# Kernel optimization log

Hardware: AMD Instinct MI355X
Metric: run time of the kernel (lower is better)

Reference implementation:

```python
import jax, jax.numpy as jnp
from jax import lax
import numpy as np

D_MODEL = 1024
BATCH = 4
SEQ = 4096
DEPTH = 2

D_MIX = D_MODEL
NSA_HEADS = 8
NSA_KV_GROUPS = 2
NSA_HEAD_DIM = 64
NSA_REP = NSA_HEADS // NSA_KV_GROUPS
CMP_BLOCK = 32
CMP_STRIDE = 16
CMP_HIDDEN = 128
SEL_BLOCK = 64
SEL_TOPN = 16
WINDOW = 512
Q_BLOCK = 128
HG_HEADS = 4
HG_DK = 128
HG_DV = 128
HG_CHUNK = 64
D_FF = 2816
ROPE_THETA = 10000.0
EPS = 1e-6
NEG = -1e30

NSA_Q_COLS = NSA_HEADS * NSA_HEAD_DIM
NSA_KV_COLS = NSA_KV_GROUPS * NSA_HEAD_DIM
NSA_GATE_COLS = 3 * NSA_HEADS
HG_K_COLS = HG_HEADS * HG_DK
HG_V_COLS = HG_HEADS * HG_DV
N_IN = NSA_Q_COLS + 6 * NSA_KV_COLS + NSA_GATE_COLS + 2 * HG_K_COLS + 2 * HG_V_COLS


def rmsnorm(x, g):
    xf = x.astype(jnp.float32)
    y = xf * lax.rsqrt(jnp.mean(xf * xf, axis=-1, keepdims=True) + EPS) * g.astype(jnp.float32)
    return y.astype(x.dtype)


def swiglu(x, w_gate, w_up, w_down):
    return (jax.nn.silu(x @ w_gate) * (x @ w_up)) @ w_down


def rope_tables(seq, dim):
    inv = 1.0 / (ROPE_THETA ** (jnp.arange(0, dim, 2, dtype=jnp.float32) / dim))
    ang = jnp.arange(seq, dtype=jnp.float32)[:, None] * inv[None, :]
    ang = jnp.concatenate([ang, ang], axis=-1)
    return jnp.cos(ang), jnp.sin(ang)


def norm_rope(x, g, cos, sin):
    xf = x.astype(jnp.float32)
    xf = xf * lax.rsqrt(jnp.mean(xf * xf, axis=-1, keepdims=True) + EPS) * g.astype(jnp.float32)
    half = xf.shape[-1] // 2
    rot = jnp.concatenate([-xf[..., half:], xf[..., :half]], axis=-1)
    y = xf * cos[None, :, None, :] + rot * sin[None, :, None, :]
    return y.astype(x.dtype)


def compress(t, idx, pos, w1, w2):
    blk = t[:, idx] + pos[None, None, :, None, :].astype(t.dtype)
    h = jax.nn.gelu(jnp.einsum("bnlgd,lde->bnge", blk, w1))
    return jnp.einsum("bnge,ed->bngd", h, w2)


def nsa_group(q, k_cmp, v_cmp, k_sel, v_sel, k_win, v_win, gates, cos, sin,
              q_gain, k_gain, cmp_pos, cmp_w1, cmp_w2):
    B, S = q.shape[0], q.shape[1]
    G, R, dh = NSA_KV_GROUPS, NSA_REP, NSA_HEAD_DIM
    dt = q.dtype
    scale = dh ** -0.5
    q = norm_rope(q, q_gain, cos, sin)
    kc = norm_rope(k_cmp, k_gain[0], cos, sin)
    ks = norm_rope(k_sel, k_gain[1], cos, sin)
    kw = norm_rope(k_win, k_gain[2], cos, sin)

    ncb = (S - CMP_BLOCK) // CMP_STRIDE + 1
    idx = jnp.arange(ncb)[:, None] * CMP_STRIDE + jnp.arange(CMP_BLOCK)[None, :]
    kc_c = compress(kc, idx, cmp_pos[0], cmp_w1[0], cmp_w2[0])
    vc_c = compress(v_cmp, idx, cmp_pos[1], cmp_w1[1], cmp_w2[1])
    cmp_end = jnp.arange(ncb) * CMP_STRIDE + CMP_BLOCK - 1

    nsb = S // SEL_BLOCK
    n_sel = min(SEL_TOPN, nsb)
    ks_blk = ks.reshape(B, nsb, SEL_BLOCK, G, dh).transpose(0, 3, 1, 2, 4)
    vs_blk = v_sel.reshape(B, nsb, SEL_BLOCK, G, dh).transpose(0, 3, 1, 2, 4)
    ci = jnp.arange(ncb)[:, None]
    sj = jnp.arange(nsb)[None, :]
    overlap = ((ci * CMP_STRIDE <= sj * SEL_BLOCK + SEL_BLOCK - 1)
               & (ci * CMP_STRIDE + CMP_BLOCK - 1 >= sj * SEL_BLOCK)).astype(jnp.float32)

    kw_pad = jnp.pad(kw, ((0, 0), (WINDOW, 0), (0, 0), (0, 0)))
    vw_pad = jnp.pad(v_win, ((0, 0), (WINDOW, 0), (0, 0), (0, 0)))
    bi = jnp.arange(B)[:, None, None, None]
    gi = jnp.arange(G)[None, :, None, None]
    jblk = jnp.arange(nsb)

    def block_fn(bq):
        start = bq * Q_BLOCK
        t = start + jnp.arange(Q_BLOCK)
        qb = lax.dynamic_slice_in_dim(q, start, Q_BLOCK, axis=1).reshape(B, Q_BLOCK, G, R, dh)
        gb = lax.dynamic_slice_in_dim(gates, start, Q_BLOCK, axis=1).reshape(B, Q_BLOCK, G, R, 3)

        s1 = jnp.einsum("bqgrd,bngd->bgrqn", qb, kc_c).astype(jnp.float32) * scale
        m1 = cmp_end[None, :] <= t[:, None]
        p1 = jnp.where(m1, jax.nn.softmax(jnp.where(m1, s1, NEG), axis=-1), 0.0)
        o_c = jnp.einsum("bgrqn,bngd->bqgrd", p1.astype(dt), vc_c)

        imp = jnp.einsum("bgrqn,nj->bgqj", p1, overlap)
        cur = t // SEL_BLOCK
        forced = (jblk[None, :] == 0) | (jblk[None, :] == cur[:, None]) | (jblk[None, :] == cur[:, None] - 1)
        valid = jblk[None, :] * SEL_BLOCK <= t[:, None]
        imp = jnp.where(valid, jnp.where(forced, jnp.inf, imp), -jnp.inf)
        _, sel = lax.top_k(imp, n_sel)
        kg = ks_blk[bi, gi, sel]
        vg = vs_blk[bi, gi, sel]
        s2 = jnp.einsum("bqgrd,bgqnld->bgrqnl", qb, kg).astype(jnp.float32) * scale
        kpos = sel[..., None] * SEL_BLOCK + jnp.arange(SEL_BLOCK)
        m2 = (kpos <= t[None, None, :, None, None])[:, :, None]
        s2 = jnp.where(m2, s2, NEG)
        p2 = jax.nn.softmax(s2.reshape(s2.shape[:4] + (-1,)), axis=-1).reshape(s2.shape)
        o_s = jnp.einsum("bgrqnl,bgqnld->bqgrd", p2.astype(dt), vg)

        kwb = lax.dynamic_slice_in_dim(kw_pad, start, Q_BLOCK + WINDOW, axis=1)
        vwb = lax.dynamic_slice_in_dim(vw_pad, start, Q_BLOCK + WINDOW, axis=1)
        kp = start - WINDOW + jnp.arange(Q_BLOCK + WINDOW)
        diff = t[:, None] - kp[None, :]
        m3 = (diff >= 0) & (diff < WINDOW) & (kp[None, :] >= 0)
        s3 = jnp.einsum("bqgrd,bkgd->bgrqk", qb, kwb).astype(jnp.float32) * scale
        p3 = jax.nn.softmax(jnp.where(m3, s3, NEG), axis=-1)
        o_w = jnp.einsum("bgrqk,bkgd->bqgrd", p3.astype(dt), vwb)

        o = gb[..., 0:1] * o_c + gb[..., 1:2] * o_s + gb[..., 2:3] * o_w
        return o.reshape(B, Q_BLOCK, NSA_HEADS * dh)

    out = lax.map(block_fn, jnp.arange(S // Q_BLOCK))
    return out.transpose(1, 0, 2, 3).reshape(B, S, NSA_HEADS * dh)


def hgrn2_group(hq, hf, hi, hg, lb, out_gain):
    B, S = hq.shape[0], hq.shape[1]
    H, dk, dv, C = HG_HEADS, HG_DK, HG_DV, S // HG_CHUNK
    dt = hq.dtype
    q = jax.nn.silu(hq.astype(jnp.float32)).reshape(B, S, H, dk)
    f = lb[None, None] + (1.0 - lb[None, None]) * jax.nn.sigmoid(hf.astype(jnp.float32).reshape(B, S, H, dk))
    logf = jnp.log(jnp.maximum(f, 1e-30))
    k = 1.0 - f
    v = hi.astype(jnp.float32).reshape(B, S, H, dv)

    def to_chunks(a):
        return a.reshape(B, C, HG_CHUNK, H, a.shape[-1]).transpose(1, 0, 3, 2, 4)

    tri = jnp.tril(jnp.ones((HG_CHUNK, HG_CHUNK), dtype=bool))

    def step(state, xs):
        qc, kc, vc, lfc = xs
        b = jnp.cumsum(lfc, axis=-2)
        decay = jnp.exp(jnp.where(tri[:, :, None], b[..., :, None, :] - b[..., None, :, :], -jnp.inf))
        a = jnp.einsum("bhtk,bhtsk,bhsk->bhts", qc, decay, kc)
        o = jnp.einsum("bhts,bhsv->bhtv", a, vc) + jnp.einsum("bhtk,bhkv->bhtv", qc * jnp.exp(b), state)
        bl = b[..., -1:, :]
        state = jnp.exp(bl)[..., 0, :, None] * state + jnp.einsum("bhsk,bhsv->bhkv", kc * jnp.exp(bl - b), vc)
        return state, o

    s0 = jnp.zeros((B, H, dk, dv), jnp.float32)
    _, o = lax.scan(step, s0, (to_chunks(q), to_chunks(k), to_chunks(v), to_chunks(logf)))
    o = o.transpose(1, 0, 3, 2, 4).reshape(B, S, H, dv)
    o = o * lax.rsqrt(jnp.mean(o * o, axis=-1, keepdims=True) + EPS) * out_gain.astype(jnp.float32)
    o = o * jax.nn.silu(hg.astype(jnp.float32).reshape(B, S, H, dv))
    return o.reshape(B, S, H * dv).astype(dt)


def setup_inputs(seed: int = 0) -> dict:
    key = jax.random.key(seed)
    ks = jax.random.split(key, 20)
    L, D, F, dh = DEPTH, D_MODEL, D_FF, NSA_HEAD_DIM

    def nrm(k, shape, scale):
        return jax.random.normal(k, shape, jnp.float32) * scale

    def gain(k, shape):
        return 1.0 + 0.01 * jax.random.normal(k, shape, jnp.float32)

    return {
        "x": nrm(ks[0], (BATCH, SEQ, D), 1.0),
        "ffn1_norm": gain(ks[1], (L, D)),
        "ffn1_w_gate": nrm(ks[2], (L, D, F), D ** -0.5),
        "ffn1_w_up": nrm(ks[3], (L, D, F), D ** -0.5),
        "ffn1_w_down": nrm(ks[4], (L, F, D), F ** -0.5),
        "mix_norm": gain(ks[5], (L, D)),
        "w_in": nrm(ks[6], (L, D, N_IN), D ** -0.5),
        "q_norm": gain(ks[7], (L, dh)),
        "k_norm": gain(ks[8], (L, 3, dh)),
        "cmp_pos": nrm(ks[9], (L, 2, CMP_BLOCK, dh), 0.02),
        "cmp_w1": nrm(ks[10], (L, 2, CMP_BLOCK, dh, CMP_HIDDEN), (CMP_BLOCK * dh) ** -0.5),
        "cmp_w2": nrm(ks[11], (L, 2, CMP_HIDDEN, dh), CMP_HIDDEN ** -0.5),
        "hgrn_lb_logits": nrm(ks[12], (L, HG_HEADS * HG_DK), 0.5),
        "hgrn_out_norm": gain(ks[13], (L, HG_DV)),
        "w_out": nrm(ks[14], (L, D_MIX, D), D_MIX ** -0.5),
        "ffn2_norm": gain(ks[15], (L, D)),
        "ffn2_w_gate": nrm(ks[16], (L, D, F), D ** -0.5),
        "ffn2_w_up": nrm(ks[17], (L, D, F), D ** -0.5),
        "ffn2_w_down": nrm(ks[18], (L, F, D), F ** -0.5),
    }


def reference(x, ffn1_norm, ffn1_w_gate, ffn1_w_up, ffn1_w_down, mix_norm, w_in, q_norm, k_norm,
              cmp_pos, cmp_w1, cmp_w2, hgrn_lb_logits, hgrn_out_norm, w_out,
              ffn2_norm, ffn2_w_gate, ffn2_w_up, ffn2_w_down):
    B, S = x.shape[0], x.shape[1]
    cos, sin = rope_tables(S, NSA_HEAD_DIM)
    lb_sm = jax.nn.softmax(hgrn_lb_logits.astype(jnp.float32), axis=0)
    lb_all = jnp.cumsum(lb_sm, axis=0) - lb_sm[0:1]
    sizes = [NSA_Q_COLS] + [NSA_KV_COLS] * 6 + [NSA_GATE_COLS, HG_K_COLS, HG_K_COLS, HG_V_COLS, HG_V_COLS]
    offsets = [int(o) for o in np.cumsum(sizes)[:-1]]

    for l in range(DEPTH):
        x = x + 0.5 * swiglu(rmsnorm(x, ffn1_norm[l]), ffn1_w_gate[l], ffn1_w_up[l], ffn1_w_down[l])
        h = rmsnorm(x, mix_norm[l])
        proj = h @ w_in[l]
        (q, kc, vc, ksl, vsl, kw, vw, gts, hq, hf, hi, hg) = jnp.split(proj, offsets, axis=-1)
        kv = lambda a: a.reshape(B, S, NSA_KV_GROUPS, NSA_HEAD_DIM)
        gates = jax.nn.sigmoid(gts.astype(jnp.float32)).reshape(B, S, NSA_HEADS, 3).astype(x.dtype)
        o_nsa = nsa_group(q.reshape(B, S, NSA_HEADS, NSA_HEAD_DIM), kv(kc), kv(vc), kv(ksl), kv(vsl),
                          kv(kw), kv(vw), gates, cos, sin, q_norm[l], k_norm[l],
                          cmp_pos[l], cmp_w1[l], cmp_w2[l])
        o_hg = hgrn2_group(hq, hf, hi, hg, lb_all[l].reshape(HG_HEADS, HG_DK), hgrn_out_norm[l])
        x = x + jnp.concatenate([o_nsa, o_hg], axis=-1) @ w_out[l]
        x = x + 0.5 * swiglu(rmsnorm(x, ffn2_norm[l]), ffn2_w_gate[l], ffn2_w_up[l], ffn2_w_down[l])
    return x
```

## Files before the change

kernel.hip:

```cpp
#include <hip/hip_runtime.h>
#include <hip/hip_cooperative_groups.h>
#include <cstdio>
#include <cstdint>
namespace cg = cooperative_groups;

typedef unsigned short u16;
typedef unsigned long long u64;
typedef __attribute__((ext_vector_type(8))) short bf16x8;
typedef __attribute__((ext_vector_type(4))) float f32x4;
typedef float f32x2_t __attribute__((ext_vector_type(2)));
typedef __bf16 bf16x2_t __attribute__((ext_vector_type(2)));

constexpr int MT = 16384;
constexpr int SL = 4096;
constexpr int DM = 1024;
constexpr int DFF = 2816;
constexpr int NINP = 3456;
constexpr float EPSV = 1e-6f;
constexpr float SCL2 = 0.125f * 1.4426950408889634f;
constexpr float NEGB = -1e30f;
constexpr float MASKV = -3.0e38f;

constexpr size_t MiB = 1u << 20;
constexpr size_t OFF_CTL   = 0;
// ... 191 lines not shown
      case 1: type = 0; s0 = p.ffn1_wd + oFF; ldsrc = DM; K = DFF; NR = DM; dst = (u16*)(ws + OFF_WD1); break;
      case 2: type = 2; s0 = p.w_in + (size_t)l * DM * 3352; ldsrc = 3352; gain = p.mix_norm + l * DM; K = DM; NR = NINP; dst = (u16*)(ws + OFF_WIN); break;
      case 3: type = 0; s0 = p.w_out + (size_t)l * DM * DM; ldsrc = DM; K = DM; NR = DM; dst = (u16*)(ws + OFF_WOUT); break;
      case 4: type = 1; s0 = p.ffn2_wg + oFF; s1 = p.ffn2_wu + oFF; ldsrc = DFF; gain = p.ffn2_norm + l * DM; K = DM; NR = 2 * DFF; dst = (u16*)(ws + OFF_WGU2); break;
      case 5: type = 0; s0 = p.ffn2_wd + oFF; ldsrc = DM; K = DFF; NR = DM; dst = (u16*)(ws + OFF_WD2); break;
      case 6: case 7: { const int kv = mi - 6; type = 0; s0 = p.cmp_w1 + (size_t)(l * 2 + kv) * 2048 * 128; ldsrc = 128; K = 2048; NR = 128; dst = (u16*)(ws + OFF_CW1T) + (size_t)kv * 128 * 2048; } break;
      default: { const int kv = mi - 8; type = 0; s0 = p.cmp_w2 + (size_t)(l * 2 + kv) * 128 * 64; ldsrc = 64; K = 128; NR = 64; dst = (u16*)(ws + OFF_CW2T) + (size_t)kv * 64 * 128; } break;
    }
    conv_matrix(type, s0, s1, ldsrc, gain, K, NR, dst, lds, cur);
  }
  if (blockIdx.x < 16 && ohalf() == 0) {
    const int kv = otid() >> 7, e = otid() & 127;
    const float* pos = p.cmp_pos + (size_t)(l * 2 + kv) * 2048 + blockIdx.x * 128;
    const float* w1 = p.cmp_w1 + ((size_t)(l * 2 + kv) * 2048 + blockIdx.x * 128) * 128;
    float sacc = 0.f;
#pragma unroll 64
    for (int i = 0; i < 128; i++) sacc += pos[i] * w1[(size_t)i * 128 + e];
    ((float*)(ws + OFF_CBP))[blockIdx.x * 256 + kv * 128 + e] = sacc;
  }
}

__device__ void phase_init(const Params& p) {
  unsigned char* ws = p.ws;
  const int tid = ofull(), lane = tid & 63, wid = tid >> 6;
  const int gw = blockIdx.x * 8 + wid, nw = gridDim.x * 8;
  float* rowss = (float*)(ws + OFF_ROWSS);
  u16* xb = (u16*)(ws + OFF_XB);
  for (int m = gw; m < MT; m += 2 * nw) {
    const int m2 = m + nw;
    const float4* xr = (const float4*)(p.x + (size_t)m * DM);
    const float4* xr2 = (const float4*)(p.x + (size_t)m2 * DM);
    float4 va[4], vb[4];
#pragma unroll
    for (int i = 0; i < 4; i++) { va[i] = xr[lane + 64 * i]; vb[i] = xr2[lane + 64 * i]; }
    float ss = 0.f, ss2 = 0.f;
#pragma unroll
    for (int i = 0; i < 4; i++) {
      const float4 v = va[i], w_ = vb[i];
      *(uint2*)(xb + (size_t)m * DM + (lane + 64 * i) * 4) = pk4(v.x, v.y, v.z, v.w);
      *(uint2*)(xb + (size_t)m2 * DM + (lane + 64 * i) * 4) = pk4(w_.x, w_.y, w_.z, w_.w);
      ss += v.x * v.x + v.y * v.y + v.z * v.z + v.w * v.w;
      ss2 += w_.x * w_.x + w_.y * w_.y + w_.z * w_.z + w_.w * w_.w;
    }
#pragma unroll
    for (int o = 32; o > 0; o >>= 1) { ss += __shfl_xor(ss, o); ss2 += __shfl_xor(ss2, o); }
    if (lane < 16) {
      rowss[(size_t)m * 16 + lane] = (lane == 0) ? ss : 0.f;
      rowss[(size_t)m2 * 16 + lane] = (lane == 0) ? ss2 : 0.f;
    }
  }
  const int gt = blockIdx.x * 512 + tid, nt = gridDim.x * 512;
  float* ct = (float*)(ws + OFF_COS);
  float* st = (float*)(ws + OFF_SIN);
  for (int i = gt; i < SL * 32; i += nt) {
    int t = i >> 5, d = i & 31;
    float inv = 1.0f / powf(10000.0f, (float)(2 * d) / 64.0f);
    float ang = (float)t * inv;
    ct[i] = cosf(ang);
    st[i] = sinf(ang);
  }
  float* lb = (float*)(ws + OFF_LB);
  for (int i = gt; i < 512; i += nt) {
    float z0 = p.lb_logits[i], z1 = p.lb_logits[512 + i];
    float mx = fmaxf(z0, z1);
    float e0 = expf(z0 - mx), e1 = expf(z1 - mx);
    lb[i] = 0.f;
    lb[512 + i] = e1 / (e0 + e1);
  }
}

template <int OFF> __device__ __forceinline__ bf16x8 ldsr128(unsigned addr) {
  bf16x8 v;
  asm volatile("ds_read_b128 %0, %1 offset:%2" : "=v"(v) : "v"(addr), "n"(OFF));
  return v;
}
__device__ __forceinline__ void lds_wait8(bf16x8& a0, bf16x8& a1, bf16x8& a2, bf16x8& a3, bf16x8& b0, bf16x8& b1, bf16x8& b2, bf16x8& b3) {
  asm volatile("s_waitcnt lgkmcnt(0)" : "+v"(a0), "+v"(a1), "+v"(a2), "+v"(a3), "+v"(b0), "+v"(b1), "+v"(b2), "+v"(b3));
}
template <int OFF> __device__ __forceinline__ uint2 ldsr64(unsigned addr) {
  uint2 v;
  asm volatile("ds_read_b64 %0, %1 offset:%2" : "=v"(v) : "v"(addr), "n"(OFF));
  return v;
}
template <int OFF> __device__ __forceinline__ uint2 ldstr64(unsigned addr) {
  uint2 v;
  asm volatile("ds_read_b64_tr_b16 %0, %1 offset:%2" : "=v"(v) : "v"(addr), "n"(OFF));
  return v;
}
constexpr int SM_GEMM = 131072;

template <bool BIG, bool M4>
__device__ __forceinline__ void gemm_main8(const u16* __restrict__ A, int lda, const u16* __restrict__ Bt, int ldb, int K,
                                           u16* sm, f32x4 (&acc)[2][4][4]) {
  constexpr int STG = BIG ? 65536 : 49152;
  const int tid = ofull(), lane = tid & 63, wid = tid >> 6;
  const int wr = BIG ? (wid >> 2) : (wid >> 1), wc = BIG ? (wid & 3) : (wid & 1);
  const int lr = lane & 15, quad = lane >> 4;
  const int ldrow = tid >> 3, lc = (tid & 7) ^ (ldrow & 7);
  const u16* ap = A + (size_t)ldrow * lda + lc * 8;
  const u16* bp = Bt + (size_t)ldrow * ldb + lc * 8;
  unsigned char* smb = (unsigned char*)sm;
#define GEMM_ISSUE(stage, k0)                                                                                         \
  do {                                                                                                                \
    _Pragma("unroll") for (int i_ = 0; i_ < 4; i_++)                                                                  \
      __builtin_amdgcn_global_load_lds((const unsigned*)(ap + (size_t)i_ * 64 * lda + (k0)),                          \
                                       (unsigned*)(smb + (stage) * STG + (tid + 512 * i_) * 16), 16, 0, 0);           \
    _Pragma("unroll") for (int i_ = 0; i_ < (BIG ? 4 : 2); i_++)                                                      \
      __builtin_amdgcn_global_load_lds((const unsigned*)(bp + (size_t)i_ * 64 * ldb + (k0)),                          \
                                       (unsigned*)(smb + (stage) * STG + 32768 + (tid + 512 * i_) * 16), 16, 0, 0);   \
  } while (0)
  const unsigned smbase = (unsigned)(size_t)smb;
  const int nk = K >> 6;
  GEMM_ISSUE(0, 0);
#pragma unroll
  for (int h = 0; h < 2; h++)
#pragma unroll
    for (int mf = 0; mf < 4; mf++)
#pragma unroll
      for (int nf = 0; nf < 4; nf++) acc[h][mf][nf] = f32x4{0.f, 0.f, 0.f, 0.f};
  const int sw0 = (quad ^ (lr & 7)) * 16, sw1 = sw0 ^ 64;
  const int arow = (wr * (BIG ? 128 : 64) + lr) * 128, brow = 32768 + (wc * 64 + lr) * 128;
#pragma unroll 1
  for (int kt = 0; kt < nk; kt++) {
    asm volatile("s_waitcnt vmcnt(0)" ::: "memory");
    __builtin_amdgcn_s_barrier();
    __builtin_amdgcn_sched_barrier(0);
    const unsigned sb_ = smbase + (kt & 1) * STG;
    if (BIG) {
      const unsigned ca0 = sb_ + arow + sw0, cb0 = sb_ + brow + sw0, ca1 = sb_ + arow + sw1, cb1 = sb_ + brow + sw1;
      bf16x8 b0[4], b1[4], af[4], ag[4];
      b0[0] = ldsr128<0>(cb0); b0[1] = ldsr128<2048>(cb0); b0[2] = ldsr128<4096>(cb0); b0[3] = ldsr128<6144>(cb0);
      af[0] = ldsr128<0>(ca0); af[1] = ldsr128<2048>(ca0); af[2] = ldsr128<4096>(ca0); af[3] = ldsr128<6144>(ca0);
      if (kt + 1 < nk) GEMM_ISSUE((kt + 1) & 1, (kt + 1) * 64);
      asm volatile("s_waitcnt lgkmcnt(0)" : "+v"(af[0]), "+v"(af[1]), "+v"(af[2]), "+v"(af[3]), "+v"(b0[0]), "+v"(b0[1]), "+v"(b0[2]), "+v"(b0[3]));
      ag[0] = ldsr128<8192>(ca0); ag[1] = ldsr128<10240>(ca0); ag[2] = ldsr128<12288>(ca0); ag[3] = ldsr128<14336>(ca0);
      __builtin_amdgcn_s_setprio(1);
#pragma unroll
      for (int mf = 0; mf < 4; mf++)
#pragma unroll
        for (int nf = 0; nf < 4; nf++) acc[0][mf][nf] = M4 ? mfma16(af[mf], b0[nf], acc[0][mf][nf]) : mfma16(b0[nf], af[mf], acc[0][mf][nf]);
      __builtin_amdgcn_s_setprio(0);
      asm volatile("s_waitcnt lgkmcnt(0)" : "+v"(ag[0]), "+v"(ag[1]), "+v"(ag[2]), "+v"(ag[3]));
      b1[0] = ldsr128<0>(cb1); b1[1] = ldsr128<2048>(cb1); b1[2] = ldsr128<4096>(cb1); b1[3] = ldsr128<6144>(cb1);
      af[0] = ldsr128<0>(ca1); af[1] = ldsr128<2048>(ca1); af[2] = ldsr128<4096>(ca1); af[3] = ldsr128<6144>(ca1);
      __builtin_amdgcn_s_setprio(1);
#pragma unroll
      for (int mf = 0; mf < 4; mf++)
#pragma unroll
        for (int nf = 0; nf < 4; nf++) acc[1][mf][nf] = M4 ? mfma16(ag[mf], b0[nf], acc[1][mf][nf]) : mfma16(b0[nf], ag[mf], acc[1][mf][nf]);
      __builtin_amdgcn_s_setprio(0);
      asm volatile("s_waitcnt lgkmcnt(0)" : "+v"(af[0]), "+v"(af[1]), "+v"(af[2]), "+v"(af[3]), "+v"(b1[0]), "+v"(b1[1]), "+v"(b1[2]), "+v"(b1[3]));
      ag[0] = ldsr128<8192>(ca1); ag[1] = ldsr128<10240>(ca1); ag[2] = ldsr128<12288>(ca1); ag[3] = ldsr128<14336>(ca1);
      __builtin_amdgcn_s_setprio(1);
#pragma unroll
      for (int mf = 0; mf < 4; mf++)
#pragma unroll
        for (int nf = 0; nf < 4; nf++) acc[0][mf][nf] = M4 ? mfma16(af[mf], b1[nf], acc[0][mf][nf]) : mfma16(b1[nf], af[mf], acc[0][mf][nf]);
      __builtin_amdgcn_s_setprio(0);
      asm volatile("s_waitcnt lgkmcnt(0)" : "+v"(ag[0]), "+v"(ag[1]), "+v"(ag[2]), "+v"(ag[3]));
      __builtin_amdgcn_s_setprio(1);
#pragma unroll
      for (int mf = 0; mf < 4; mf++)
#pragma unroll
        for (int nf = 0; nf < 4; nf++) acc[1][mf][nf] = M4 ? mfma16(ag[mf], b1[nf], acc[1][mf][nf]) : mfma16(b1[nf], ag[mf], acc[1][mf][nf]);
      __builtin_amdgcn_s_setprio(0);
    } else {
      const unsigned ca0 = sb_ + arow + sw0, cb0 = sb_ + brow + sw0, ca1 = sb_ + arow + sw1, cb1 = sb_ + brow + sw1;
      bf16x8 b0[4], a0[4], b1[4], a1[4];
      b0[0] = ldsr128<0>(cb0); b0[1] = ldsr128<2048>(cb0); b0[2] = ldsr128<4096>(cb0); b0[3] = ldsr128<6144>(cb0);
      a0[0] = ldsr128<0>(ca0); a0[1] = ldsr128<2048>(ca0); a0[2] = ldsr128<4096>(ca0); a0[3] = ldsr128<6144>(ca0);
      if (kt + 1 < nk) GEMM_ISSUE((kt + 1) & 1, (kt + 1) * 64);
// ... 576 lines not shown
  kf[0][0] = ldsr128<0>(ka0); kf[1][0] = ldsr128<2048>(ka0); kf[2][0] = ldsr128<4096>(ka0); kf[3][0] = ldsr128<6144>(ka0);
  kf[0][1] = ldsr128<0>(ka1); kf[1][1] = ldsr128<2048>(ka1); kf[2][1] = ldsr128<4096>(ka1); kf[3][1] = ldsr128<6144>(ka1);
  asm volatile("s_waitcnt lgkmcnt(0)"
               : "+v"(kf[0][0]), "+v"(kf[1][0]), "+v"(kf[2][0]), "+v"(kf[3][0]), "+v"(kf[0][1]), "+v"(kf[1][1]), "+v"(kf[2][1]), "+v"(kf[3][1]));
  f32x4 s[2][4];
  __builtin_amdgcn_s_setprio(1);
#pragma unroll
  for (int rg = 0; rg < 2; rg++)
#pragma unroll
    for (int f = 0; f < 4; f++) {
      s[rg][f] = mfma16(kf[f][0], qf[rg][0], f32x4{0.f, 0.f, 0.f, 0.f});
      s[rg][f] = mfma16(kf[f][1], qf[rg][1], s[rg][f]);
    }
  __builtin_amdgcn_s_setprio(0);
  const unsigned vbase = (unsigned)(size_t)lV + lr * 128 + (quad & 1) * 8;
  const unsigned va0 = vbase + (((quad >> 1)) ^ sw) * 16, va1 = vbase + ((2 + (quad >> 1)) ^ sw) * 16;
  const unsigned va2 = vbase + ((4 + (quad >> 1)) ^ sw) * 16, va3 = vbase + ((6 + (quad >> 1)) ^ sw) * 16;
  uint2 vl[4][2], vh[4][2];
  vl[0][0] = ldsr64<0>(va0); vh[0][0] = ldsr64<0>(va1); vl[0][1] = ldsr64<0>(va2); vh[0][1] = ldsr64<0>(va3);
  vl[1][0] = ldsr64<2048>(va0); vh[1][0] = ldsr64<2048>(va1); vl[1][1] = ldsr64<2048>(va2); vh[1][1] = ldsr64<2048>(va3);
  vl[2][0] = ldsr64<4096>(va0); vh[2][0] = ldsr64<4096>(va1); vl[2][1] = ldsr64<4096>(va2); vh[2][1] = ldsr64<4096>(va3);
  vl[3][0] = ldsr64<6144>(va0); vh[3][0] = ldsr64<6144>(va1); vl[3][1] = ldsr64<6144>(va2); vh[3][1] = ldsr64<6144>(va3);
  bf16x8 pf[2][2];
  bf16x8 vf[4][2];
#pragma unroll
  for (int rg = 0; rg < 2; rg++) {
    const int t = tq[rg];
    const bool rowok = win ? true : (((msk[rg] >> kb) & 1ull) != 0);
    const int tlo = win ? t - 511 : 0;
    float ps = 0.f;
    if (fast) {
#pragma unroll
      for (int f = 0; f < 4; f++)
#pragma unroll
        for (int j = 0; j < 4; j++) {
          const float pv = ex2(rowok ? s[rg][f][j] : -1000.f);
          s[rg][f][j] = pv;
          ps += pv;
        }
    } else {
#pragma unroll
      for (int f = 0; f < 4; f++)
#pragma unroll
        for (int j = 0; j < 4; j++) {
          const int key = kb * 64 + f * 16 + quad * 4 + j;
          const bool ok = rowok && (key <= t) && (key >= tlo);
          const float pv = ex2(ok ? s[rg][f][j] : -1000.f);
          s[rg][f][j] = pv;
          ps += pv;
        }
    }
    fs.l[rg] += ps;
#pragma unroll
    for (int gp = 0; gp < 2; gp++)
      pf[rg][gp] = mk8(pk4(s[rg][2 * gp][0], s[rg][2 * gp][1], s[rg][2 * gp][2], s[rg][2 * gp][3]),
                       pk4(s[rg][2 * gp + 1][0], s[rg][2 * gp + 1][1], s[rg][2 * gp + 1][2], s[rg][2 * gp + 1][3]));
    if (rg == 0) {
      asm volatile("s_waitcnt lgkmcnt(0)"
                   : "+v"(vl[0][0]), "+v"(vh[0][0]), "+v"(vl[0][1]), "+v"(vh[0][1]), "+v"(vl[1][0]), "+v"(vh[1][0]), "+v"(vl[1][1]), "+v"(vh[1][1]),
                     "+v"(vl[2][0]), "+v"(vh[2][0]), "+v"(vl[2][1]), "+v"(vh[2][1]), "+v"(vl[3][0]), "+v"(vh[3][0]), "+v"(vl[3][1]), "+v"(vh[3][1]));
#pragma unroll
      for (int df = 0; df < 4; df++)
#pragma unroll
        for (int gp = 0; gp < 2; gp++) vf[df][gp] = mk8(vl[df][gp], vh[df][gp]);
    }
    __builtin_amdgcn_s_setprio(1);
#pragma unroll
    for (int df = 0; df < 4; df++)
#pragma unroll
      for (int gp = 0; gp < 2; gp++) fs.O[rg][df] = mfma16(vf[df][gp], pf[rg][gp], fs.O[rg][df]);
    __builtin_amdgcn_s_setprio(0);
  }
}

__device__ __forceinline__ void flash_reset(FlashState& fs) {
#pragma unroll
  for (int rg = 0; rg < 2; rg++) {
    fs.m[rg] = NEGB; fs.l[rg] = 0.f;
#pragma unroll
    for (int df = 0; df < 4; df++) fs.O[rg][df] = f32x4{0.f, 0.f, 0.f, 0.f};
  }
}

__device__ __forceinline__ void flash_commit(FlashState& fs, const float* gates, u16* mix, int b, int head, const int (&tq)[2], int gi) {
  const int lane = threadIdx.x & 63, quad = lane >> 4;
#pragma unroll
  for (int rg = 0; rg < 2; rg++) {
    float lsum = fs.l[rg];
    lsum += __shfl_xor(lsum, 16);
    lsum += __shfl_xor(lsum, 32);
    const float gg = gates[((size_t)(b * SL + tq[rg])) * 24 + head * 3 + gi];
    const float sc = gg / lsum;
    u16* mp = mix + ((size_t)(b * SL + tq[rg])) * 1024 + head * 64 + quad * 4;
    uint2 pvv[4];
#pragma unroll
    for (int df = 0; df < 4; df++) pvv[df] = *(const uint2*)(mp + df * 16);
#pragma unroll
    for (int df = 0; df < 4; df++) {
      const uint2 pv = pvv[df];
      const float c0 = bf2f((u16)(pv.x & 0xffff)), c1 = bf2f((u16)(pv.x >> 16)), c2 = bf2f((u16)(pv.y & 0xffff)), c3 = bf2f((u16)(pv.y >> 16));
      *(uint2*)(mp + df * 16) = pk4(fs.O[rg][df][0] * sc + c0, fs.O[rg][df][1] * sc + c1, fs.O[rg][df][2] * sc + c2, fs.O[rg][df][3] * sc + c3);
    }
  }
}

__device__ void nsa_attn_item(const Params& p, int item, unsigned char* lds, volatile int* totx) {
  unsigned char* ws = p.ws;
  const int tid = otid(), lane = tid & 63, w = tid >> 6, lr = lane & 15, quad = lane >> 4;
  const int bg = item & 7, ti = item >> 3, t0 = ti * 32;
  const int b = bg >> 1, g = bg & 1, head = g * 4 + w;
  bf16x8 qf[2][2];
  int tq[2];
#pragma unroll
  for (int rg = 0; rg < 2; rg++) {
    tq[rg] = t0 + rg * 16 + lr;
    const u16* qp = (const u16*)(ws + OFF_Q) + ((size_t)(b * SL + tq[rg])) * 512 + head * 64 + quad * 8;
    qf[rg][0] = *(const bf16x8*)qp;
    qf[rg][1] = *(const bf16x8*)(qp + 32);
  }
  const u64* selp = (const u64*)(ws + OFF_SEL) + (size_t)bg * SL;
  u64 msk[2] = {selp[tq[0]], selp[tq[1]]};
  unsigned ulo = (unsigned)(msk[0] | msk[1]), uhi = (unsigned)((msk[0] | msk[1]) >> 32);
#pragma unroll
  for (int o = 1; o < 16; o <<= 1) { ulo |= __shfl_xor(ulo, o); uhi |= __shfl_xor(uhi, o); }
  ulo = __builtin_amdgcn_readfirstlane(ulo);
  uhi = __builtin_amdgcn_readfirstlane(uhi);
  u64 un = ((u64)uhi << 32) | ulo;
  const int nsel = __builtin_popcountll(un);
  const int wlo = t0 - 511 > 0 ? (t0 - 511) >> 6 : 0;
  const int whi = (t0 + 31) >> 6;
  const int total = nsel + (whi - wlo + 1);
  const u16* Ks = (const u16*)(ws + OFF_KS) + (size_t)bg * SL * 64;
  const u16* Vs = (const u16*)(ws + OFF_VST) + (size_t)bg * 64 * SL;
  const u16* Kw = (const u16*)(ws + OFF_KW) + (size_t)bg * SL * 64;
  const u16* Vw = (const u16*)(ws + OFF_VWT) + (size_t)bg * 64 * SL;
  const int drow = tid >> 3, dlc = (tid & 7) ^ ((drow >> 1) & 7);
#define ATT_ISSUE(stage, Kp, Vp, kb_)                                                                                  \
  do {                                                                                                                 \
    _Pragma("unroll") for (int i_ = 0; i_ < 2; i_++) {                                                                 \
      __builtin_amdgcn_global_load_lds((const unsigned*)((Kp) + ((size_t)((kb_) * 64 + drow + 32 * i_)) * 64 + dlc * 8), \
                                       (unsigned*)(lds + (stage) * 16384 + (tid + 256 * i_) * 16), 16, 0, 0);          \
      __builtin_amdgcn_global_load_lds((const unsigned*)((Vp) + (size_t)(drow + 32 * i_) * SL + (kb_) * 64 + dlc * 8), \
                                       (unsigned*)(lds + (stage) * 16384 + 8192 + (tid + 256 * i_) * 16), 16, 0, 0);   \
    }                                                                                                                  \
  } while (0)
  const int npairs = (total + 1) >> 1;
  {
    const int half_ = ohalf();
    if (tid == 0) totx[half_] = npairs;
    __syncthreads();
  }
  const int tmaxb = totx[0] > totx[1] ? totx[0] : totx[1];
  FlashState fs;
  const float* gp_ = (const float*)(ws + OFF_GATES);
  flash_reset(fs);
  u64 rem_i = un;
  int ii = 0;
#define ATT_ISSUE_NEXT(slot)                                                                 \
  do {                                                                                       \
    if (ii < total) {                                                                        \
      if (ii < nsel) { const int kb_ = __builtin_ctzll(rem_i); rem_i &= rem_i - 1; ATT_ISSUE(slot, Ks, Vs, kb_); } \
      else { const int kb_ = wlo + (ii - nsel); ATT_ISSUE(slot, Kw, Vw, kb_); }              \
      ii++;                                                                                  \
    }                                                                                        \
  } while (0)
  ATT_ISSUE_NEXT(0);
  ATT_ISSUE_NEXT(1);
  u64 rem_c = un;
#pragma unroll 1
  for (int pi = 0; pi < tmaxb; pi++) {
    asm volatile("s_waitcnt vmcnt(0)" ::: "memory");
    __builtin_amdgcn_s_barrier();
    __builtin_amdgcn_sched_barrier(0);
    if (pi >= npairs) continue;
    const int sbase = (pi & 1) * 2;
    ATT_ISSUE_NEXT((sbase ^ 2));
    ATT_ISSUE_NEXT((sbase ^ 2) + 1);
#pragma unroll 1
    for (int sub = 0; sub < 2; sub++) {
      const int i = 2 * pi + sub;
      if (i >= total) break;
      int kb_cur;
      if (i < nsel) { kb_cur = __builtin_ctzll(rem_c); rem_c &= rem_c - 1; }
      else kb_cur = wlo + (i - nsel);
      if (i == nsel) {
        flash_commit(fs, gp_, (u16*)(ws + OFF_MIX), b, head, tq, 1);
        flash_reset(fs);
      }
      const unsigned char* lK = lds + (sbase + sub) * 16384;
      const bool winb = i >= nsel;
      const bool fast = winb ? ((kb_cur * 64 >= t0 + 31 - 511) && (kb_cur * 64 + 63 <= t0)) : (kb_cur < (t0 >> 6));
      flash_block(fs, qf, lK, lK + 8192, kb_cur, winb, fast, tq, msk);
    }
  }
#undef ATT_ISSUE_NEXT
  flash_commit(fs, gp_, (u16*)(ws + OFF_MIX), b, head, tq, 2);
  __syncthreads();
#undef ATT_ISSUE
}

__device__ void hgrn_u_item(const Params& p, int item) {
  unsigned char* ws = p.ws;
  const int tid_ = otid(); const int lane = tid_ & 63, w = tid_ >> 6, lr = lane & 15, quad = lane >> 4;
  const int bh = item >> 6, c = item & 63, b = bh >> 2, h = bh & 3;
  const size_t tokb = (size_t)b * SL + c * 64;
  const u16* ktT = (const u16*)(ws + OFF_KTT);
  const u16* vhT = (const u16*)(ws + OFF_VHT);
  f32x4 acc[2][8];
#pragma unroll
  for (int i = 0; i < 2; i++)
#pragma unroll
    for (int d = 0; d < 8; d++) acc[i][d] = f32x4{0.f, 0.f, 0.f, 0.f};
#pragma unroll
  for (int ks = 0; ks < 2; ks++) {
    bf16x8 a[2];
#pragma unroll
    for (int i = 0; i < 2; i++) a[i] = *(const bf16x8*)(ktT + (size_t)(h * 128 + (2 * w + i) * 16 + lr) * MT + tokb + ks * 32 + quad * 8);
#pragma unroll
    for (int d = 0; d < 8; d++) {
      const bf16x8 bv = *(const bf16x8*)(vhT + (size_t)(h * 128 + d * 16 + lr) * MT + tokb + ks * 32 + quad * 8);
#pragma unroll
      for (int i = 0; i < 2; i++) acc[i][d] = mfma16(a[i], bv, acc[i][d]);
    }
  }
  u16* US = (u16*)p.out;
#pragma unroll
  for (int i = 0; i < 2; i++)
#pragma unroll
    for (int d = 0; d < 8; d++)
      *(uint2*)(US + ((size_t)(bh * 64 + c) * 128 + d * 16 + lr) * 128 + (2 * w + i) * 16 + quad * 4) =
          pk4(acc[i][d][0], acc[i][d][1], acc[i][d][2], acc[i][d][3]);
}

__device__ void hgrn_scan_item(const Params& p, int item) {
  unsigned char* ws = p.ws;
  const int gidx = item * 256 + otid();
  const int bh = gidx >> 13, dv = (gidx >> 6) & 127, dk = (gidx & 63) * 2, b = bh >> 2, h = bh & 3;
  unsigned* up = (unsigned*)((u16*)p.out + ((size_t)bh * 64 * 128 + dv) * 128 + dk);
  const size_t foff = (size_t)(b * 64) * 512 + h * 128 + dk;
  const float* pem = (const float*)(ws + OFF_CVEM) + foff;
  const float* pdl = (const float*)(ws + OFF_CVDL) + foff;
  const float* pe1 = (const float*)(ws + OFF_CVE1) + foff;
  float S0 = 0.f, S1 = 0.f;
  unsigned ua[8], ub[8];
  float2 ema[8], dla[8], e1a[8], emb[8], dlb[8], e1b[8];
#pragma unroll
  for (int i = 0; i < 8; i++) {
    ua[i] = up[(size_t)i * 8192];
    ema[i] = *(const float2*)(pem + i * 512); dla[i] = *(const float2*)(pdl + i * 512); e1a[i] = *(const float2*)(pe1 + i * 512);
  }
#pragma unroll 1
  for (int g = 0; g < 8; g++) {
    if (g < 7) {
#pragma unroll
      for (int i = 0; i < 8; i++) {
        const int c = (g + 1) * 8 + i;
        ub[i] = up[(size_t)c * 8192];
        emb[i] = *(const float2*)(pem + c * 512); dlb[i] = *(const float2*)(pdl + c * 512); e1b[i] = *(const float2*)(pe1 + c * 512);
      }
    }
#pragma unroll
    for (int i = 0; i < 8; i++) {
      const int c = g * 8 + i;
      const float u0 = bf2f((u16)(ua[i] & 0xffff)), u1 = bf2f((u16)(ua[i] >> 16));
      up[(size_t)c * 8192] = pk2(ema[i].x * S0, ema[i].y * S1);
      S0 = dla[i].x * S0 + e1a[i].x * u0;
      S1 = dla[i].y * S1 + e1a[i].y * u1;
    }
#pragma unroll
    for (int i = 0; i < 8; i++) { ua[i] = ub[i]; ema[i] = emb[i]; dla[i] = dlb[i]; e1a[i] = e1b[i]; }
  }
}

__device__ void hgrn_out_item(const Params& p, int l, int item, u16* lds) {
  unsigned char* ws = p.ws;
  const int tid = otid(), lane = tid & 63, w = tid >> 6, lr = lane & 15, quad = lane >> 4;
  const int bh = item >> 6, c = item & 63, b = bh >> 2, h = bh & 3;
  const size_t tokb = (size_t)b * SL + c * 64;
  const u16* qtT = (const u16*)(ws + OFF_QTT);
  const u16* ktT = (const u16*)(ws + OFF_KTT);
  u16* lq = lds;
  u16* lk = lds + 128 * 68;
  uint4 vqa[4], vka[4];
#pragma unroll
  for (int i = 0; i < 4; i++) {
    const int cid = tid + 256 * i, row = cid >> 3, c8 = (cid & 7) * 8;
    vqa[i] = *(const uint4*)(qtT + (size_t)(h * 128 + row) * MT + tokb + c8);
    vka[i] = *(const uint4*)(ktT + (size_t)(h * 128 + row) * MT + tokb + c8);
  }
#pragma unroll
  for (int i = 0; i < 4; i++) {
    const int cid = tid + 256 * i, row = cid >> 3, c8 = (cid & 7) * 8;
    unsigned* dq = (unsigned*)(lq + row * 68 + c8);
    unsigned* dk = (unsigned*)(lk + row * 68 + c8);
    dq[0] = vqa[i].x; dq[1] = vqa[i].y; dq[2] = vqa[i].z; dq[3] = vqa[i].w;
    dk[0] = vka[i].x; dk[1] = vka[i].y; dk[2] = vka[i].z; dk[3] = vka[i].w;
  }
  __syncthreads();
  const unsigned trq = (unsigned)(size_t)lq + ((quad * 8 + (lr >> 2)) * 68 + 16 * w + 4 * (lr & 3)) * 2;
  bf16x8 qB[4];
  {
    uint2 a0 = ldstr64<0>(trq), b0 = ldstr64<544>(trq), a1 = ldstr64<4352>(trq), b1 = ldstr64<4352 + 544>(trq);
    uint2 a2 = ldstr64<8704>(trq), b2 = ldstr64<8704 + 544>(trq), a3 = ldstr64<13056>(trq), b3 = ldstr64<13056 + 544>(trq);
    asm volatile("s_waitcnt lgkmcnt(0)" : "+v"(a0), "+v"(b0), "+v"(a1), "+v"(b1), "+v"(a2), "+v"(b2), "+v"(a3), "+v"(b3));
    qB[0] = mk8(a0, b0); qB[1] = mk8(a1, b1); qB[2] = mk8(a2, b2); qB[3] = mk8(a3, b3);
  }
  const unsigned trk = (unsigned)(size_t)lk + ((quad * 8 + (lr >> 2)) * 68 + 4 * (lr & 3)) * 2;
  f32x4 D1[4];
#pragma unroll
  for (int sf = 0; sf < 4; sf++) {
    D1[sf] = f32x4{0.f, 0.f, 0.f, 0.f};
    if (sf <= w) {
      {
        const unsigned ak = trk + sf * 32;
        uint2 a0 = ldstr64<0>(ak), b0 = ldstr64<544>(ak), a1 = ldstr64<4352>(ak), b1 = ldstr64<4352 + 544>(ak);
        uint2 a2 = ldstr64<8704>(ak), b2 = ldstr64<8704 + 544>(ak), a3 = ldstr64<13056>(ak), b3 = ldstr64<13056 + 544>(ak);
        asm volatile("s_waitcnt lgkmcnt(0)" : "+v"(a0), "+v"(b0), "+v"(a1), "+v"(b1), "+v"(a2), "+v"(b2), "+v"(a3), "+v"(b3));
        D1[sf] = mfma16(mk8(a0, b0), qB[0], D1[sf]);
        D1[sf] = mfma16(mk8(a1, b1), qB[1], D1[sf]);
        D1[sf] = mfma16(mk8(a2, b2), qB[2], D1[sf]);
        D1[sf] = mfma16(mk8(a3, b3), qB[3], D1[sf]);
      }
    }
    const int tt = 16 * w + lr;
#pragma unroll
    for (int j = 0; j < 4; j++) {
      const int s_ = sf * 16 + quad * 4 + j;
      if (s_ > tt) D1[sf][j] = 0.f;
    }
  }
  bf16x8 pB[2];
#pragma unroll
  for (int gp = 0; gp < 2; gp++)
    pB[gp] = mk8(pk4(D1[2 * gp][0], D1[2 * gp][1], D1[2 * gp][2], D1[2 * gp][3]),
                 pk4(D1[2 * gp + 1][0], D1[2 * gp + 1][1], D1[2 * gp + 1][2], D1[2 * gp + 1][3]));
  const u16* vhT = (const u16*)(ws + OFF_VHT);
  const u16* US = (const u16*)p.out;
  f32x4 o[8];
#pragma unroll
  for (int d = 0; d < 8; d++) {
    o[d] = f32x4{0.f, 0.f, 0.f, 0.f};
    const u16* vp = vhT + (size_t)(h * 128 + d * 16 + lr) * MT + tokb + quad * 4;
#pragma unroll
    for (int gp = 0; gp < 2; gp++) {
      if (gp * 2 <= w) {
        const bf16x8 vf = mk8(*(const uint2*)(vp + gp * 32), *(const uint2*)(vp + gp * 32 + 16));
        o[d] = mfma16(vf, pB[gp], o[d]);
      }
    }
    const u16* sp = US + ((size_t)(bh * 64 + c) * 128 + d * 16 + lr) * 128 + quad * 8;
#pragma unroll
    for (int ks = 0; ks < 4; ks++) o[d] = mfma16(*(const bf16x8*)(sp + ks * 32), qB[ks], o[d]);
    if (d & 1) __builtin_amdgcn_sched_barrier(0);
  }
  float ss = 0.f;
#pragma unroll
  for (int d = 0; d < 8; d++)
#pragma unroll
    for (int j = 0; j < 4; j++) ss += o[d][j] * o[d][j];
  ss += __shfl_xor(ss, 16);
  ss += __shfl_xor(ss, 32);
  const float r = rsqrtf(ss * (1.f / 128.f) + EPSV);
  const size_t m = tokb + 16 * w + lr;
  const u16* hgp = (const u16*)(ws + OFF_HG) + m * 512 + h * 128 + quad * 4;
  const float* og = p.out_norm + l * 128 + quad * 4;
  u16* mp = (u16*)(ws + OFF_MIX) + m * 1024 + 512 + h * 128 + quad * 4;
  uint2 hvv[8];
#pragma unroll
  for (int d = 0; d < 8; d++) hvv[d] = *(const uint2*)(hgp + d * 16);
#pragma unroll
  for (int d = 0; d < 8; d++) {
    const uint2 hv = hvv[d];
    const float4 g4 = *(const float4*)(og + d * 16);
    const float h0 = bf2f((u16)(hv.x & 0xffff)), h1 = bf2f((u16)(hv.x >> 16)), h2 = bf2f((u16)(hv.y & 0xffff)), h3 = bf2f((u16)(hv.y >> 16));
    *(uint2*)(mp + d * 16) = pk4(o[d][0] * r * g4.x * siluf_(h0), o[d][1] * r * g4.y * siluf_(h1),
                                 o[d][2] * r * g4.z * siluf_(h2), o[d][3] * r * g4.w * siluf_(h3));
  }
  __syncthreads();
}

__global__ void __launch_bounds__(512, 2) fwd_mega(Params p) {
  __shared__ __attribute__((aligned(16))) unsigned char smem[2 * 73728 + 1024];
  __shared__ unsigned xbst[2];
  __shared__ int totx[2];
  unsigned char* ws = p.ws;
  XcdBarrier gb;
  gb.bar = (unsigned*)(ws + OFF_CTL); gb.x = xb_xcc_id(); gb.st = xbst;
  if (threadIdx.x == 0) { xbst[0] = 0u; xbst[1] = 0u; (void)xb_add(&gb.bar[XB_XCNT(gb.x)], 1u); }
  __syncthreads();
  if (p.never) cg::this_grid().sync();
  const int half = ohalf();
  const int G = gridDim.x * 2, bid = blockIdx.x * 2 + half;
  unsigned char* hsm = smem + half * 73728;
  float* rowss = (float*)(ws + OFF_ROWSS);
  u16* xb = (u16*)(ws + OFF_XB);
  u16* Hb = (u16*)(ws + OFF_H);
  u16* mix = (u16*)(ws + OFF_MIX);

  phase_init(p);
#pragma unroll 1
  for (int l = 0; l < 2; l++) {
    phase_convert(p, l, (float*)smem);
    grid_bar(gb);
    phase_gemm(p, l, G_UP, xb, DM, (const u16*)(ws + OFF_WGU1), DM, DM, 22, rowss + (size_t)(3 * l) * MT * 16, nullptr, 0.f, Hb, (u16*)smem);
// ... 67 lines not shown
```

Measured before the change: 2.358 ms.

## Hoist NSA mix read-modify-write into registers; replace transpose LDS reads with scalar gathers

```diff
diff --git a/kernel.hip b/kernel.hip
--- a/kernel.hip
+++ b/kernel.hip
@@ -297,11 +297,6 @@
   asm volatile("ds_read_b64 %0, %1 offset:%2" : "=v"(v) : "v"(addr), "n"(OFF));
   return v;
 }
-template <int OFF> __device__ __forceinline__ uint2 ldstr64(unsigned addr) {
-  uint2 v;
-  asm volatile("ds_read_b64_tr_b16 %0, %1 offset:%2" : "=v"(v) : "v"(addr), "n"(OFF));
-  return v;
-}
 constexpr int SM_GEMM = 131072;
 
 template <bool BIG, bool M4>
@@ -1044,8 +1039,7 @@
   }
 }
 
-__device__ __forceinline__ void flash_commit(FlashState& fs, const float* gates, u16* mix, int b, int head, const int (&tq)[2], int gi) {
-  const int lane = threadIdx.x & 63, quad = lane >> 4;
+__device__ __forceinline__ void flash_fold(FlashState& fs, const float* gates, int b, int head, const int (&tq)[2], int gi, uint2 (&pvv)[2][4]) {
 #pragma unroll
   for (int rg = 0; rg < 2; rg++) {
     float lsum = fs.l[rg];
@@ -1053,15 +1047,11 @@
     lsum += __shfl_xor(lsum, 32);
     const float gg = gates[((size_t)(b * SL + tq[rg])) * 24 + head * 3 + gi];
     const float sc = gg / lsum;
-    u16* mp = mix + ((size_t)(b * SL + tq[rg])) * 1024 + head * 64 + quad * 4;
-    uint2 pvv[4];
-#pragma unroll
-    for (int df = 0; df < 4; df++) pvv[df] = *(const uint2*)(mp + df * 16);
 #pragma unroll
     for (int df = 0; df < 4; df++) {
-      const uint2 pv = pvv[df];
+      const uint2 pv = pvv[rg][df];
       const float c0 = bf2f((u16)(pv.x & 0xffff)), c1 = bf2f((u16)(pv.x >> 16)), c2 = bf2f((u16)(pv.y & 0xffff)), c3 = bf2f((u16)(pv.y >> 16));
-      *(uint2*)(mp + df * 16) = pk4(fs.O[rg][df][0] * sc + c0, fs.O[rg][df][1] * sc + c1, fs.O[rg][df][2] * sc + c2, fs.O[rg][df][3] * sc + c3);
+      pvv[rg][df] = pk4(fs.O[rg][df][0] * sc + c0, fs.O[rg][df][1] * sc + c1, fs.O[rg][df][2] * sc + c2, fs.O[rg][df][3] * sc + c3);
     }
   }
 }
@@ -1082,6 +1072,12 @@
   }
   const u64* selp = (const u64*)(ws + OFF_SEL) + (size_t)bg * SL;
   u64 msk[2] = {selp[tq[0]], selp[tq[1]]};
+  uint2 pvv[2][4];
+#pragma unroll
+  for (int rg = 0; rg < 2; rg++)
+#pragma unroll
+    for (int df = 0; df < 4; df++)
+      pvv[rg][df] = *(const uint2*)((const u16*)(ws + OFF_MIX) + ((size_t)(b * SL + tq[rg])) * 1024 + head * 64 + quad * 4 + df * 16);
   unsigned ulo = (unsigned)(msk[0] | msk[1]), uhi = (unsigned)((msk[0] | msk[1]) >> 32);
 #pragma unroll
   for (int o = 1; o < 16; o <<= 1) { ulo |= __shfl_xor(ulo, o); uhi |= __shfl_xor(uhi, o); }
@@ -1146,7 +1142,7 @@
       if (i < nsel) { kb_cur = __builtin_ctzll(rem_c); rem_c &= rem_c - 1; }
       else kb_cur = wlo + (i - nsel);
       if (i == nsel) {
-        flash_commit(fs, gp_, (u16*)(ws + OFF_MIX), b, head, tq, 1);
+        flash_fold(fs, gp_, b, head, tq, 1, pvv);
         flash_reset(fs);
       }
       const unsigned char* lK = lds + (sbase + sub) * 16384;
@@ -1156,7 +1152,12 @@
     }
   }
 #undef ATT_ISSUE_NEXT
-  flash_commit(fs, gp_, (u16*)(ws + OFF_MIX), b, head, tq, 2);
+  flash_fold(fs, gp_, b, head, tq, 2, pvv);
+#pragma unroll
+  for (int rg = 0; rg < 2; rg++)
+#pragma unroll
+    for (int df = 0; df < 4; df++)
+      *(uint2*)((u16*)(ws + OFF_MIX) + ((size_t)(b * SL + tq[rg])) * 1024 + head * 64 + quad * 4 + df * 16) = pvv[rg][df];
   __syncthreads();
 #undef ATT_ISSUE
 }
@@ -1242,7 +1243,7 @@
   const u16* qtT = (const u16*)(ws + OFF_QTT);
   const u16* ktT = (const u16*)(ws + OFF_KTT);
   u16* lq = lds;
-  u16* lk = lds + 128 * 68;
+  u16* lk = lds + 128 * 66;
   uint4 vqa[4], vka[4];
 #pragma unroll
   for (int i = 0; i < 4; i++) {
@@ -1253,35 +1254,31 @@
 #pragma unroll
   for (int i = 0; i < 4; i++) {
     const int cid = tid + 256 * i, row = cid >> 3, c8 = (cid & 7) * 8;
-    unsigned* dq = (unsigned*)(lq + row * 68 + c8);
-    unsigned* dk = (unsigned*)(lk + row * 68 + c8);
+    unsigned* dq = (unsigned*)(lq + row * 66 + c8);
+    unsigned* dk = (unsigned*)(lk + row * 66 + c8);
     dq[0] = vqa[i].x; dq[1] = vqa[i].y; dq[2] = vqa[i].z; dq[3] = vqa[i].w;
     dk[0] = vka[i].x; dk[1] = vka[i].y; dk[2] = vka[i].z; dk[3] = vka[i].w;
   }
   __syncthreads();
-  const unsigned trq = (unsigned)(size_t)lq + ((quad * 8 + (lr >> 2)) * 68 + 16 * w + 4 * (lr & 3)) * 2;
   bf16x8 qB[4];
-  {
-    uint2 a0 = ldstr64<0>(trq), b0 = ldstr64<544>(trq), a1 = ldstr64<4352>(trq), b1 = ldstr64<4352 + 544>(trq);
-    uint2 a2 = ldstr64<8704>(trq), b2 = ldstr64<8704 + 544>(trq), a3 = ldstr64<13056>(trq), b3 = ldstr64<13056 + 544>(trq);
-    asm volatile("s_waitcnt lgkmcnt(0)" : "+v"(a0), "+v"(b0), "+v"(a1), "+v"(b1), "+v"(a2), "+v"(b2), "+v"(a3), "+v"(b3));
-    qB[0] = mk8(a0, b0); qB[1] = mk8(a1, b1); qB[2] = mk8(a2, b2); qB[3] = mk8(a3, b3);
-  }
-  const unsigned trk = (unsigned)(size_t)lk + ((quad * 8 + (lr >> 2)) * 68 + 4 * (lr & 3)) * 2;
+#pragma unroll
+  for (int ks = 0; ks < 4; ks++) {
+    bf16x8 v;
+#pragma unroll
+    for (int i = 0; i < 8; i++) v[i] = (short)lq[(ks * 32 + quad * 8 + i) * 66 + 16 * w + lr];
+    qB[ks] = v;
+  }
   f32x4 D1[4];
 #pragma unroll
   for (int sf = 0; sf < 4; sf++) {
     D1[sf] = f32x4{0.f, 0.f, 0.f, 0.f};
     if (sf <= w) {
-      {
-        const unsigned ak = trk + sf * 32;
-        uint2 a0 = ldstr64<0>(ak), b0 = ldstr64<544>(ak), a1 = ldstr64<4352>(ak), b1 = ldstr64<4352 + 544>(ak);
-        uint2 a2 = ldstr64<8704>(ak), b2 = ldstr64<8704 + 544>(ak), a3 = ldstr64<13056>(ak), b3 = ldstr64<13056 + 544>(ak);
-        asm volatile("s_waitcnt lgkmcnt(0)" : "+v"(a0), "+v"(b0), "+v"(a1), "+v"(b1), "+v"(a2), "+v"(b2), "+v"(a3), "+v"(b3));
-        D1[sf] = mfma16(mk8(a0, b0), qB[0], D1[sf]);
-        D1[sf] = mfma16(mk8(a1, b1), qB[1], D1[sf]);
-        D1[sf] = mfma16(mk8(a2, b2), qB[2], D1[sf]);
-        D1[sf] = mfma16(mk8(a3, b3), qB[3], D1[sf]);
+#pragma unroll
+      for (int ks = 0; ks < 4; ks++) {
+        bf16x8 v;
+#pragma unroll
+        for (int i = 0; i < 8; i++) v[i] = (short)lk[(ks * 32 + quad * 8 + i) * 66 + sf * 16 + lr];
+        D1[sf] = mfma16(v, qB[ks], D1[sf]);
       }
     }
     const int tt = 16 * w + lr;
```

After: 2.328 ms. Within noise of the previous version (-1.3%).
